# Kernel optimization log

Measured on AMD Instinct MI355X. Metric: run time of the kernel, lower is better.

The kernel has to match this reference:

```python
import jax, jax.numpy as jnp
from jax import lax

D_MODEL = 1024
BATCH = 4
SEQ = 8192
DEPTH = 2

N_EVEN = (DEPTH + 1) // 2
N_ODD = DEPTH // 2
D_FF = 2816
EPS = 1e-6
ROPE_THETA = 500000.0
HEAD_DIM = 64
ROT_DIM = HEAD_DIM // 4
Q_BLOCK = 128
NEG = -1e30
BIG = 1e30

LRU_WIDTH = D_MODEL // 2
LRU_BLOCKS = 8
LRU_BLOCK_DIM = LRU_WIDTH // LRU_BLOCKS
CONV_WIDTH = 4
LRU_C = 8.0
MOBA_HEADS = (D_MODEL // 2) // HEAD_DIM
MOBA_WIDTH = MOBA_HEADS * HEAD_DIM
MOBA_BLOCK = 256
MOBA_TOPK = 3
IN0_WIDTH = 2 * LRU_WIDTH + 3 * MOBA_WIDTH
MIX0_WIDTH = LRU_WIDTH + MOBA_WIDTH

NSA_HEADS = D_MODEL // HEAD_DIM
NSA_KV_GROUPS = 2
NSA_HPG = NSA_HEADS // NSA_KV_GROUPS
CMP_LEN = 32
CMP_STRIDE = 16
SEL_BLOCK = 64
SEL_TOPK = 16
WINDOW = 512
CMP_HIDDEN = 128
NSA_QD = NSA_HEADS * HEAD_DIM
NSA_KVD = NSA_KV_GROUPS * HEAD_DIM
IN1_WIDTH = NSA_QD + 6 * NSA_KVD + 3 * NSA_HEADS
MIX1_WIDTH = NSA_QD


def rmsnorm(x, g):
    xf = x.astype(jnp.float32)
    y = xf * lax.rsqrt(jnp.mean(xf * xf, axis=-1, keepdims=True) + EPS)
    return (y * g.astype(jnp.float32)).astype(x.dtype)


def modulate(h, shift, scale):
    return h * (1.0 + scale[:, None, :]) + shift[:, None, :]


def swiglu(h, w1, w2):
    a, b = jnp.split(h @ w1, 2, axis=-1)
    return (jax.nn.silu(a) * b) @ w2


def rope_partial(x, pos):
    half = ROT_DIM // 2
    freqs = ROPE_THETA ** (-jnp.arange(half, dtype=jnp.float32) * 2.0 / ROT_DIM)
    ang = pos[:, None] * freqs[None, :]
    cos = jnp.cos(ang).astype(x.dtype)
    sin = jnp.sin(ang).astype(x.dtype)
    x1 = x[..., :half]
    x2 = x[..., half:ROT_DIM]
    return jnp.concatenate([x1 * cos - x2 * sin, x2 * cos + x1 * sin, x[..., ROT_DIM:]], axis=-1)


def masked_softmax(logits, mask):
    p = jax.nn.softmax(jnp.where(mask, logits, NEG), axis=-1)
    return jnp.where(mask, p, 0.0)


def causal_depthwise_conv(x, w, b):
    y = lax.conv_general_dilated(x, w[:, None, :], window_strides=(1,),
                                 padding=((CONV_WIDTH - 1, 0),),
                                 dimension_numbers=('NWC', 'WIO', 'NWC'),
                                 feature_group_count=x.shape[-1])
    return y + b


def rg_lru(x, wa, ba, wx, bx, lam):
    B, S, C = x.shape
    xb = x.reshape(B, S, LRU_BLOCKS, LRU_BLOCK_DIM)
    r = jax.nn.sigmoid(jnp.einsum('bsni,nij->bsnj', xb, wa) + ba).reshape(B, S, C)
    i = jax.nn.sigmoid(jnp.einsum('bsni,nij->bsnj', xb, wx) + bx).reshape(B, S, C)
    log_a = -LRU_C * r.astype(jnp.float32) * jax.nn.softplus(-lam.astype(jnp.float32))
    a = jnp.exp(log_a)
    mult = jnp.sqrt(-jnp.expm1(2.0 * log_a))
    bterm = mult * (i * x).astype(jnp.float32)

    def combine(left, right):
        a_l, b_l = left
        a_r, b_r = right
        return a_l * a_r, a_r * b_l + b_r

    _, h = lax.associative_scan(combine, (a, bterm), axis=1)
    return h.astype(x.dtype)


def moba_attention(q, k, v):
    B, H, S, dh = q.shape
    scale = dh ** -0.5
    nb = -(-S // MOBA_BLOCK)
    pad = nb * MOBA_BLOCK - S
    kp = jnp.pad(k, ((0, 0), (0, 0), (0, pad), (0, 0))).reshape(B, H, nb, MOBA_BLOCK, dh)
    vp = jnp.pad(v, ((0, 0), (0, 0), (0, pad), (0, 0))).reshape(B, H, nb, MOBA_BLOCK, dh)
    centroid = jnp.mean(kp.astype(jnp.float32), axis=3)
    t = jnp.arange(S)
    qblk = t // MOBA_BLOCK
    gate = jnp.einsum('bhsd,bhnd->bhsn', q.astype(jnp.float32), centroid)
    past = jnp.arange(nb)[None, :] < qblk[:, None]
    gate = jnp.where(past, gate, -jnp.inf)
    _, top_idx = lax.top_k(gate, min(MOBA_TOPK, nb))
    own = jnp.broadcast_to(qblk[:, None], (B, H, S, 1)).astype(top_idx.dtype)
    sel_idx = jnp.concatenate([top_idx, own], axis=-1)
    sel_valid = jnp.concatenate([top_idx < qblk[:, None], jnp.ones((B, H, S, 1), bool)], axis=-1)

    nq = S // Q_BLOCK

    def to_blocks(a):
        return jnp.moveaxis(a.reshape(B, H, nq, Q_BLOCK, *a.shape[3:]), 2, 0)

    b_ix = jnp.arange(B)[:, None, None, None]
    h_ix = jnp.arange(H)[None, :, None, None]
    offs = jnp.arange(MOBA_BLOCK)

    def step(args):
        qb, idx, valid, t0 = args
        kg = kp[b_ix, h_ix, idx]
        vg = vp[b_ix, h_ix, idx]
        s = jnp.einsum('bhqd,bhqnkd->bhqnk', qb, kg).astype(jnp.float32) * scale
        tq = t0 + jnp.arange(Q_BLOCK)
        kpos = idx[..., None] * MOBA_BLOCK + offs
        mask = valid[..., None] & (kpos <= tq[:, None, None])
        p = masked_softmax(s.reshape(B, H, Q_BLOCK, -1), mask.reshape(B, H, Q_BLOCK, -1)).reshape(s.shape)
        return jnp.einsum('bhqnk,bhqnkd->bhqd', p.astype(v.dtype), vg)

    out = lax.map(step, (to_blocks(q), to_blocks(sel_idx), to_blocks(sel_valid), jnp.arange(nq) * Q_BLOCK))
    return jnp.moveaxis(out, 0, 2).reshape(B, H, S, dh)


def mixer_lru_moba(h, in_w, conv_w, conv_b, wa, ba, wx, bx, lam, out_w, pos):
    B, S, _ = h.shape
    u = h @ in_w
    o1 = LRU_WIDTH
    o2 = 2 * LRU_WIDTH
    x_lru, g_lru, q, k, v = jnp.split(u, [o1, o2, o2 + MOBA_WIDTH, o2 + 2 * MOBA_WIDTH], axis=-1)
    xc = causal_depthwise_conv(x_lru, conv_w, conv_b)
    y_lru = rg_lru(xc, wa, ba, wx, bx, lam) * jax.nn.gelu(g_lru)

    def heads(a):
        return a.reshape(B, S, MOBA_HEADS, HEAD_DIM).transpose(0, 2, 1, 3)

    q = rope_partial(heads(q), pos)
    k = rope_partial(heads(k), pos)
    y_att = moba_attention(q, k, heads(v)).transpose(0, 2, 1, 3).reshape(B, S, MOBA_WIDTH)
    return jnp.concatenate([y_lru, y_att], axis=-1) @ out_w


def compress(kv, pos_emb, w1, w2):
    B, G, S, dh = kv.shape
    c = kv.reshape(B, G, S // CMP_STRIDE, CMP_STRIDE, dh)
    blocks = jnp.concatenate([c[:, :, :-1], c[:, :, 1:]], axis=3)
    nc = blocks.shape[2]
    blocks = (blocks + pos_emb).reshape(B, G, nc, CMP_LEN * dh)
    return jax.nn.gelu(blocks @ w1) @ w2


def mixer_nsa(h, in_w, cmp_pos, cmp_w1, cmp_w2, out_w, pos):
    B, S, _ = h.shape
    G, R, dh = NSA_KV_GROUPS, NSA_HPG, HEAD_DIM
    scale = dh ** -0.5
    u = h @ in_w
    cuts = [NSA_QD + i * NSA_KVD for i in range(7)]
    q, kc, vc, ks, vs, kw, vw, gl = jnp.split(u, cuts, axis=-1)
    q = q.reshape(B, S, G, R, dh).transpose(0, 2, 3, 1, 4)

    def kvh(a):
        return a.reshape(B, S, G, dh).transpose(0, 2, 1, 3)

    q_rope = rope_partial(q, pos)
    kcmp = compress(kvh(kc), cmp_pos[0], cmp_w1[0], cmp_w2[0])
    vcmp = compress(kvh(vc), cmp_pos[1], cmp_w1[1], cmp_w2[1])
    nc = kcmp.shape[2]
    ns = S // SEL_BLOCK
    ks_blocks = rope_partial(kvh(ks), pos).reshape(B, G, ns, SEL_BLOCK, dh)
    vs_blocks = kvh(vs).reshape(B, G, ns, SEL_BLOCK, dh)
    kw_pad = jnp.pad(rope_partial(kvh(kw), pos), ((0, 0), (0, 0), (WINDOW, 0), (0, 0)))
    vw_pad = jnp.pad(kvh(vw), ((0, 0), (0, 0), (WINDOW, 0), (0, 0)))
    gates = jax.nn.sigmoid(gl).reshape(B, S, NSA_HEADS, 3)

    cmp_end = jnp.arange(nc) * CMP_STRIDE + CMP_LEN - 1
    ci = jnp.arange(nc)[:, None] * CMP_STRIDE
    sj = jnp.arange(ns)[None, :] * SEL_BLOCK
    overlap = jnp.clip(jnp.minimum(ci + CMP_LEN, sj + SEL_BLOCK) - jnp.maximum(ci, sj), 0, None).astype(jnp.float32) / CMP_LEN
    n_sel = min(SEL_TOPK, ns)
    b_ix = jnp.arange(B)[:, None, None, None]
    g_ix = jnp.arange(G)[None, :, None, None]
    offs = jnp.arange(SEL_BLOCK)
    jn = jnp.arange(ns)
    nq = S // Q_BLOCK

    def to_blocks(a):
        return jnp.moveaxis(a.reshape(B, G, R, nq, Q_BLOCK, dh), 3, 0)

    def step(args):
        qn, qr, t0 = args
        tq = t0 + jnp.arange(Q_BLOCK)
        s_c = jnp.einsum('bgrqd,bgcd->bgrqc', qn, kcmp).astype(jnp.float32) * scale
        p_c = masked_softmax(s_c, cmp_end[None, :] <= tq[:, None])
        o_c = jnp.einsum('bgrqc,bgcd->bgrqd', p_c.astype(vcmp.dtype), vcmp)
        imp = jnp.einsum('bgrqc,cn->bgqn', p_c, overlap)
        blk_t = tq // SEL_BLOCK
        forced = (jn[None, :] == 0) | (jn[None, :] == blk_t[:, None]) | (jn[None, :] == blk_t[:, None] - 1)
        imp = jnp.where(forced, BIG, imp)
        imp = jnp.where(jn[None, :] <= blk_t[:, None], imp, -jnp.inf)
        _, idx = lax.top_k(imp, n_sel)
        kg = ks_blocks[b_ix, g_ix, idx]
        vg = vs_blocks[b_ix, g_ix, idx]
        s_s = jnp.einsum('bgrqd,bgqnkd->bgrqnk', qr, kg).astype(jnp.float32) * scale
        kpos = idx[..., None] * SEL_BLOCK + offs
        m_s = (kpos <= tq[:, None, None])[:, :, None]
        p_s = masked_softmax(s_s.reshape(B, G, R, Q_BLOCK, -1), m_s.reshape(B, G, 1, Q_BLOCK, -1)).reshape(s_s.shape)
        o_s = jnp.einsum('bgrqnk,bgqnkd->bgrqd', p_s.astype(vg.dtype), vg)
        kwb = lax.dynamic_slice_in_dim(kw_pad, t0, Q_BLOCK + WINDOW, axis=2)
        vwb = lax.dynamic_slice_in_dim(vw_pad, t0, Q_BLOCK + WINDOW, axis=2)
        s_w = jnp.einsum('bgrqd,bgkd->bgrqk', qr, kwb).astype(jnp.float32) * scale
        kpos_w = t0 - WINDOW + jnp.arange(Q_BLOCK + WINDOW)
        diff = tq[:, None] - kpos_w[None, :]
        m_w = (diff >= 0) & (diff < WINDOW) & (kpos_w[None, :] >= 0)
        p_w = masked_softmax(s_w, m_w)
        o_w = jnp.einsum('bgrqk,bgkd->bgrqd', p_w.astype(vwb.dtype), vwb)
        return jnp.stack([o_c, o_s, o_w], axis=-2)

    out = lax.map(step, (to_blocks(q), to_blocks(q_rope), jnp.arange(nq) * Q_BLOCK))
    out = out.transpose(1, 0, 4, 2, 3, 5, 6).reshape(B, S, NSA_HEADS, 3, dh)
    y = jnp.einsum('bshc,bshcd->bshd', gates, out).reshape(B, S, MIX1_WIDTH)
    return y @ out_w


def setup_inputs(seed: int = 0) -> dict:
    key = jax.random.key(seed)
    ks = jax.random.split(key, 24)
    f32 = jnp.float32
    D = D_MODEL

# ... rest of the reference not shown
```

## Files before the change

### kernel.hip

```cpp
#include <hip/hip_runtime.h>
#include <hip/hip_cooperative_groups.h>
#include <stdint.h>
#include <stdio.h>
#include <string.h>
namespace cg = cooperative_groups;

typedef unsigned short u16;
typedef __attribute__((ext_vector_type(8))) short bf16x8;
typedef __attribute__((ext_vector_type(4))) short s16x4;
typedef __attribute__((ext_vector_type(4))) float f32x4;
typedef __attribute__((ext_vector_type(16))) float f32x16;
typedef __attribute__((ext_vector_type(4))) int i32x4;
typedef __attribute__((ext_vector_type(4))) unsigned u32x4;
typedef __attribute__((ext_vector_type(2))) unsigned u32x2;

#define DI __device__ __forceinline__
#define MFMA32(a, b, c) __builtin_amdgcn_mfma_f32_32x32x16_bf16((a), (b), (c), 0, 0, 0)
#define MFMA16(a, b, c) __builtin_amdgcn_mfma_f32_16x16x32_bf16((a), (b), (c), 0, 0, 0)

constexpr int NB = 4, SEQ = 8192, DM = 1024, NT = NB * SEQ, DFF = 2816;
constexpr int IN0 = 2560, IN1 = 1840, IN1P = 2048;
constexpr int NTHR = 512;
constexpr int NJOBS = 32;

// ... 126 lines not shown
  const long lda = td.lda, kts = td.kts, ldb = td.ldb;
  const int nt = td.nt;
#define SA(b, h) (shm + ((b) * 2 + (h)) * HT)
#define SB(b, h) (shm + (4 + (b) * 2 + (h)) * HT)
  unsigned voffA, voffB;
  {
    int r0_, c0_;
    stage_rc<2>(tid * 16, r0_, c0_);
    voffA = (unsigned)(r0_ * (int)lda + c0_);
    voffB = (unsigned)(r0_ * (int)ldb + c0_);
  }
#define STAGE_A(P, hf, kt)                                                                                     \
  do {                                                                                                         \
    _Pragma("unroll") for (int _i = 0; _i < 2; ++_i)                                                           \
      __builtin_amdgcn_global_load_lds((const unsigned*)((ABASE + (long)((hf) * HALF + 64 * _i) * lda + (long)(kt) * kts) + voffA), \
                                       (__attribute__((address_space(3))) unsigned*)((char*)(P) + tid * 16 + _i * 8192), 16, 0, 0); \
  } while (0)
#define STAGE_B(P, hf, kt)                                                                                     \
  do {                                                                                                         \
    _Pragma("unroll") for (int _i = 0; _i < 2; ++_i)                                                           \
      __builtin_amdgcn_global_load_lds((const unsigned*)((BBASE + (long)((hf) * HALF + 64 * _i) * ldb + (long)(kt) * BK) + voffB), \
                                       (__attribute__((address_space(3))) unsigned*)((char*)(P) + tid * 16 + _i * 8192), 16, 0, 0); \
  } while (0)
#define LDA_(dst, b, h)                                    \
  _Pragma("unroll") for (int m = 0; m < 4; ++m)            \
  _Pragma("unroll") for (int k = 0; k < 2; ++k)            \
      dst[m][k] = *(const bf16x8*)((const char*)SA(b, h) + lds_byte<2>(wr * 64 + m * 16 + fr, k * 32 + fq * 8))
#define LDB_(dst, b, h)                                    \
  _Pragma("unroll") for (int n = 0; n < 2; ++n)            \
  _Pragma("unroll") for (int k = 0; k < 2; ++k)            \
      dst[n][k] = *(const bf16x8*)((const char*)SB(b, h) + lds_byte<2>(wc * 32 + n * 16 + fr, k * 32 + fq * 8))
#define MMA_(ai, bj, AT, BT)                                                           \
  do {                                                                                 \
    __builtin_amdgcn_s_setprio(1);                                                     \
    _Pragma("unroll") for (int m = 0; m < 4; ++m)                                      \
    _Pragma("unroll") for (int n = 0; n < 2; ++n)                                      \
    _Pragma("unroll") for (int k = 0; k < 2; ++k)                                      \
        acc[ai][bj][m][n] = MFMA16(AT[m][k], BT[n][k], acc[ai][bj][m][n]);             \
    __builtin_amdgcn_s_setprio(0);                                                     \
  } while (0)
#define WV(n) asm volatile("s_waitcnt vmcnt(" #n ")" ::: "memory")
#define WL(n) asm volatile("s_waitcnt lgkmcnt(" #n ")" ::: "memory")
#define BAR __builtin_amdgcn_s_barrier()
#define SCHED __builtin_amdgcn_sched_barrier(0)
  Acc8 acc;
#pragma unroll
  for (int a = 0; a < 2; ++a)
#pragma unroll
    for (int b = 0; b < 2; ++b)
#pragma unroll
      for (int m = 0; m < 4; ++m)
#pragma unroll
        for (int n = 0; n < 2; ++n) acc[a][b][m][n] = f32x4{0.f, 0.f, 0.f, 0.f};
  bf16x8 At[4][2], B0[2][2], B1[2][2];
  if (first) {
    STAGE_B(SB(0, 0), 0, 0); STAGE_A(SA(0, 0), 0, 0);
    STAGE_B(SB(0, 1), 1, 0); STAGE_A(SA(0, 1), 1, 0);
  }
  if (wr == 1) BAR;
  WV(4); BAR;
  STAGE_B(SB(1, 0), 0, 1); STAGE_A(SA(1, 0), 0, 1); STAGE_B(SB(1, 1), 1, 1);
  WV(6); BAR;
  for (int t = 0; t < nt - 2; t += 2) {
    LDB_(B0, 0, 0); SCHED; LDA_(At, 0, 0); STAGE_A(SA(1, 1), 1, t + 1);
    WL(8); BAR; WL(0); MMA_(0, 0, At, B0); BAR; SCHED;
    LDB_(B1, 0, 1); STAGE_B(SB(0, 0), 0, t + 2);
    BAR; WL(0); MMA_(0, 1, At, B1); BAR;
    LDA_(At, 0, 1); STAGE_A(SA(0, 0), 0, t + 2);
    BAR; WL(0); MMA_(1, 0, At, B0); BAR; SCHED;
    STAGE_B(SB(0, 1), 1, t + 2);
    WV(6); BAR; MMA_(1, 1, At, B1); BAR;
    LDB_(B0, 1, 0); SCHED; LDA_(At, 1, 0); STAGE_A(SA(0, 1), 1, t + 2);
    WL(8); BAR; WL(0); MMA_(0, 0, At, B0); BAR; SCHED;
    LDB_(B1, 1, 1); STAGE_B(SB(1, 0), 0, t + 3);
    BAR; WL(0); MMA_(0, 1, At, B1); BAR;
    LDA_(At, 1, 1); STAGE_A(SA(1, 0), 0, t + 3);
    BAR; WL(0); MMA_(1, 0, At, B0); BAR; SCHED;
    STAGE_B(SB(1, 1), 1, t + 3);
    WV(6); BAR; MMA_(1, 1, At, B1); BAR;
  }
  { LDB_(B0, 0, 0); LDA_(At, 0, 0); STAGE_A(SA(1, 1), 1, nt - 1);
    BAR; WL(0); MMA_(0, 0, At, B0); BAR;
    LDB_(B1, 0, 1); BAR; WL(0); MMA_(0, 1, At, B1); BAR;
    LDA_(At, 0, 1); WV(4); BAR; WL(0); MMA_(1, 0, At, B0); MMA_(1, 1, At, B1); BAR; }
  { LDB_(B0, 1, 0); LDA_(At, 1, 0); WV(2); BAR; WL(0); MMA_(0, 0, At, B0); BAR;
    LDB_(B1, 1, 1); WV(0); BAR; WL(0); MMA_(0, 1, At, B1); BAR;
    LDA_(At, 1, 1); BAR; WL(0); MMA_(1, 0, At, B0); MMA_(1, 1, At, B1); BAR; }
  if (wr == 0) BAR;
  if (has_next) {
    ABASE = tdn.a;
    BBASE = tdn.b;
    STAGE_B(SB(0, 0), 0, 0); STAGE_A(SA(0, 0), 0, 0);
    STAGE_B(SB(0, 1), 1, 0); STAGE_A(SA(0, 1), 1, 0);
  }
  epi(pm, pn, acc, wr, wc, fr, fq);
  asm volatile("s_waitcnt vmcnt(0)" ::: "memory");
  __syncthreads();
#undef SA
#undef SB
#undef STAGE_A
#undef STAGE_B
#undef LDA_
#undef LDB_
#undef MMA_
#undef WV
#undef WL
#undef BAR
#undef SCHED
}

template <class Desc, class Epi>
DI void gemm_phase(int ws, int gx, int gslot, char* shm, int nM, int nN, Desc desc, Epi epi) {
  const int ntiles = nM * nN;
  const int G = gridDim.x, bid = blockIdx.x;
  const bool xcdmap = (G % 8 == 0) && (ntiles % 8 == 0);
  const int per = ntiles / 8, slots = G / 8;
  auto tile_at = [&](int i, int& pm, int& pn) -> bool {
    int t;
    if (xcdmap) {
      int lt = gslot + slots * i;
      if (lt >= per) return false;
      t = gx * per + lt;
    } else {
      t = bid + G * i;
      if (t >= ntiles) return false;
    }
    const int WGM = 8;
    int nig = WGM * nN, gid = t / nig, fm = gid * WGM, gsz = min(nM - fm, WGM);
    pm = fm + ((t % nig) % gsz);
    pn = (t % nig) / gsz;
    return true;
  };
  __syncthreads();
  int pm, pn;
  if (!tile_at(0, pm, pn)) return;
  TileDesc td = desc(pm, pn);
  bool first = true;
  for (int i = 0;; ++i) {
    int pmn = 0, pnn = 0;
    const bool more = tile_at(i + 1, pmn, pnn);
    TileDesc tdn = td;
    if (more) tdn = desc(pmn, pnn);
    gemm_tile(ws, shm, td, epi, pm, pn, first, more, tdn);
    if (!more) break;
    td = tdn; pm = pmn; pn = pnn; first = false;
  }
}

DI float wave_sum(float v) {
  v += shxf<32>(v); v += shxf<16>(v); v += shxf<8>(v); v += shxf<4>(v); v += shxf<2>(v); v += shxf<1>(v);
  return v;
}

DI void norm_phase(int ws, int gx, int gslot, const float* __restrict__ x, u16* __restrict__ h, const float* __restrict__ g, const float* __restrict__ shift,
                   const float* __restrict__ scale  ) {
  const int tid_ = mytid(ws), wid = tid_ >> 6, lane = tid_ & 63;
  const int rbase = gx * (NT / 8) + gslot * (NT / 8 / (gridDim.x / 8)) + wid * (NT / 8 / (gridDim.x / 8) / 8);
  const int rcnt = NT / 8 / (gridDim.x / 8) / 8;
  for (int row = rbase; row < rbase + rcnt; ++row) {
    const float4* xr = (const float4*)(x + (long)row * DM);
    float4 v[4];
    float ss = 0.f;
#pragma unroll
    for (int i = 0; i < 4; ++i) {
      v[i] = xr[lane + 64 * i];
      ss += v[i].x * v[i].x + v[i].y * v[i].y + v[i].z * v[i].z + v[i].w * v[i].w;
    }
    ss = wave_sum(ss);
    const float rs = rsqrtf(ss * (1.f / DM) + 1e-6f);
    const int b = row >> 13;
#pragma unroll
    for (int i = 0; i < 4; ++i) {
      const int c4 = lane + 64 * i;
      const float4 gg = ((const float4*)g)[c4];
      const float4 sc = ((const float4*)(scale + (long)b * 9216))[c4];
      const float4 sh = ((const float4*)(shift + (long)b * 9216))[c4];
      float y0 = v[i].x * rs * gg.x * (1.f + sc.x) + sh.x;
      float y1 = v[i].y * rs * gg.y * (1.f + sc.y) + sh.y;
      float y2 = v[i].z * rs * gg.z * (1.f + sc.z) + sh.z;
      float y3 = v[i].w * rs * gg.w * (1.f + sc.w) + sh.w;
      u32x2 pk = {pack2(y0, y1), pack2(y2, y3)};
      wt64(h + (long)row * DM + c4 * 4, pk);
    }
  }
}

DI void final_norm_phase(int ws, int gx, int gslot, float* __restrict__ x, const float* __restrict__ g) {
  const int tid_ = mytid(ws), wid = tid_ >> 6, lane = tid_ & 63;
  const int rbase = gx * (NT / 8) + gslot * (NT / 8 / (gridDim.x / 8)) + wid * (NT / 8 / (gridDim.x / 8) / 8);
  const int rcnt = NT / 8 / (gridDim.x / 8) / 8;
  for (int row = rbase; row < rbase + rcnt; ++row) {
    float4* xr = (float4*)(x + (long)row * DM);
    float4 v[4];
    float ss = 0.f;
#pragma unroll
    for (int i = 0; i < 4; ++i) {
      v[i] = xr[lane + 64 * i];
      ss += v[i].x * v[i].x + v[i].y * v[i].y + v[i].z * v[i].z + v[i].w * v[i].w;
    }
    ss = wave_sum(ss);
    const float rs = rsqrtf(ss * (1.f / DM) + 1e-6f);
#pragma unroll
    for (int i = 0; i < 4; ++i) {
      const int c4 = lane + 64 * i;
      const float4 gg = ((const float4*)g)[c4];
      float4 o = {v[i].x * rs * gg.x, v[i].y * rs * gg.y, v[i].z * rs * gg.z, v[i].w * rs * gg.w};
      xr[c4] = o;
    }
  }
}

DI void prep_phase(int ws, PP p, char* shm) {
  const int tid = mytid(ws);
  float* fs = (float*)shm;
  const int n_tr = p->ntr_tiles;
  const int n_mod = 2 * 144;
  const int n_cv = 8;
  const int n_rope = 128;
  const int n_misc = 1;
  const int total = n_tr + n_mod + n_cv + n_rope + n_misc;
  for (int it = blockIdx.x; it < total; it += gridDim.x) {
    if (it < n_tr) {
      int j = 0;
      for (int q = 1; q < p->njobs; ++q)
        if (it >= p->jobs[q].tile0) j = q;
      TJob jb;
      jb.src = p->jobs[j].src; jb.dst = p->jobs[j].dst; jb.K = p->jobs[j].K; jb.N = p->jobs[j].N; jb.ldn = p->jobs[j].ldn; jb.perm = p->jobs[j].perm; jb.tile0 = p->jobs[j].tile0; jb.ntn = p->jobs[j].ntn;
      const int lt = it - jb.tile0;
      const int ngn = (jb.ntn + 3) >> 2;
      const int tk = lt / ngn, tg4 = lt % ngn;
      const int k0 = tk * 64;
      float4 v[4][2];
#pragma unroll
      for (int u = 0; u < 4; ++u)
#pragma unroll
        for (int rep = 0; rep < 2; ++rep) {
          const int idx = tid + rep * 512, r = idx >> 4, c4 = idx & 15;
          const int n = (tg4 * 4 + u) * 64 + c4 * 4;
          v[u][rep] = float4{0.f, 0.f, 0.f, 0.f};
          if (tg4 * 4 + u < jb.ntn && n < jb.N) v[u][rep] = *(const float4*)(jb.src + (long)(k0 + r) * jb.ldn + n);
        }
#pragma unroll
      for (int u = 0; u < 4; ++u)
#pragma unroll
        for (int rep = 0; rep < 2; ++rep) {
          const int idx = tid + rep * 512, r = idx >> 4, c4 = idx & 15;
          float* f = fs + u * (64 * 65) + r * 65 + c4 * 4;
          f[0] = v[u][rep].x; f[1] = v[u][rep].y; f[2] = v[u][rep].z; f[3] = v[u][rep].w;
        }
      __syncthreads();
#pragma unroll
      for (int u = 0; u < 4; ++u) {
        if (tg4 * 4 + u < jb.ntn) {
          const int n = tid >> 3, ks = tid & 7;
          float e[8];
#pragma unroll
          for (int q = 0; q < 8; ++q) e[q] = fs[u * (64 * 65) + (ks * 8 + q) * 65 + n];
          int ng = (tg4 * 4 + u) * 64 + n, drow = ng;
          if (jb.perm == 1) {
            int isb = ng >= DFF ? 1 : 0, jj = ng - isb * DFF;
            drow = (jj >> 4) * 32 + isb * 16 + (jj & 15);
          }
          u32x4 pk = {pack2(e[0], e[1]), pack2(e[2], e[3]), pack2(e[4], e[5]), pack2(e[6], e[7])};
          wt128(jb.dst + (long)drow * jb.K + k0 + ks * 8, pk);
        }
      }
      __syncthreads();
    } else if (it < n_tr + n_mod) {
      const int q = it - n_tr, l = q / 144, cg0 = (q % 144) * 64;
      for (int i = tid; i < 4096; i += NTHR) {
        float cv = p->c[i];
        fs[i] = cv / (1.f + __expf(-cv));
      }
      __syncthreads();
      const int col = tid & 63, kg = tid >> 6;
      const float* w = p->mod_w + (long)l * DM * 9216 + cg0 + col;
      float a0 = 0.f, a1 = 0.f, a2 = 0.f, a3 = 0.f;
#pragma unroll 16
      for (int k = kg * 128; k < kg * 128 + 128; ++k) {
        float wv = w[(long)k * 9216];
        a0 += fs[k] * wv;
        a1 += fs[1024 + k] * wv;
        a2 += fs[2048 + k] * wv;
        a3 += fs[3072 + k] * wv;
      }
      __syncthreads();
      float* red = fs;
      red[(kg * 4 + 0) * 64 + col] = a0;
      red[(kg * 4 + 1) * 64 + col] = a1;
      red[(kg * 4 + 2) * 64 + col] = a2;
      red[(kg * 4 + 3) * 64 + col] = a3;
      __syncthreads();
      if (tid < 256) {
        int b = tid >> 6;
        float s = 0.f;
#pragma unroll
        for (int g = 0; g < 8; ++g) s += red[(g * 4 + b) * 64 + col];
        wt32f(p->mod + ((long)l * 4 + b) * 9216 + cg0 + col, s + p->mod_b[(long)l * 9216 + cg0 + col]);
      }
      __syncthreads();
    } else if (it < n_tr + n_mod + n_cv) {
      const int q = it - n_tr - n_mod, kv = q >> 2, n = (q & 3) * 32 + (tid & 31), kg = tid >> 5;
      const float* w1 = p->cmp_w1 + (long)kv * 2048 * 128;
      const float* pe = p->cmp_pos + (long)kv * 2048;
      float a = 0.f;
      for (int k = kg * 128; k < kg * 128 + 128; ++k) a += pe[k] * w1[(long)k * 128 + n];
      fs[kg * 32 + (tid & 31)] = a;
      __syncthreads();
      if (tid < 32) {
        float s = 0.f;
        for (int g = 0; g < 16; ++g) s += fs[g * 32 + tid];
        p->cvec[kv * 128 + (q & 3) * 32 + tid] = s;
      }
      __syncthreads();
    } else if (it < n_tr + n_mod + n_cv + n_rope) {
      const int q = it - n_tr - n_mod - n_cv;
      const int e = q * 512 + tid, pos = e >> 3, i = e & 7;
      const float freq = powf(500000.f, -(float)i * 0.125f);
      const float angf = (float)pos * freq;
      const double ang = (double)angf;
      const double n = rint(ang * 0.15915494309189535);
      double r = fma(-n, 6.283185307179586, ang);
      r = fma(-n, 2.4492935982947064e-16, r);
      const float rf = (float)r;
      p->rope[pos * 16 + i] = cosf(rf);
      p->rope[pos * 16 + 8 + i] = sinf(rf);
    } else {
      if (tid < 512) {
        int bg = tid >> 6, d = tid & 63;
        p->kcmp[((long)bg * 512 + 511) * 64 + d] = 0;
        p->vcmpT[((long)bg * 64 + d) * 512 + 511] = 0;
        p->mcnt[tid] = 0u;
        p->mcnt[512 + tid] = 0u;
        if (tid < 64) { p->ctr[tid] = 0u; p->xcnt[tid] = 0u; }
        p->lbar[tid] = 0u;
      }
    }
  }
}

constexpr int KVS = 72;
constexpr int KVT = 64 * KVS;
constexpr float SCL2 = 0.125f * 1.4426950408889634f;

DI void qk_tile(const u16* Ks, const bf16x8* qf, f32x16* s, int rl, int hh) {
#pragma unroll
  for (int kb = 0; kb < 2; ++kb) {
#pragma unroll
    for (int i = 0; i < 16; ++i) s[kb][i] = 0.f;
#pragma unroll
    for (int ks = 0; ks < 4; ++ks) {
      bf16x8 a = *(const bf16x8*)(Ks + (kb * 32 + rl) * KVS + ks * 16 + hh * 8);
      s[kb] = MFMA32(a, qf[ks], s[kb]);
    }
  }
}
DI void pv_tile(const u16* Vs, const f32x16* s, f32x16* o, int rl, int hh) {
#pragma unroll
  for (int kk = 0; kk < 4; ++kk) {
    const int kb = kk >> 1, i0 = 8 * (kk & 1);
    bf16x8 pf = pack8(s[kb][i0], s[kb][i0 + 1], s[kb][i0 + 2], s[kb][i0 + 3], s[kb][i0 + 4], s[kb][i0 + 5], s[kb][i0 + 6], s[kb][i0 + 7]);
#pragma unroll
// ... 699 lines not shown
    };
    uint32_t pfx = 0;
#pragma unroll 1
    for (int b = 31; b >= 0; --b) {
      const uint32_t cand = pfx | (1u << b);
      int c = 0;
#pragma unroll
      for (int e = 0; e < 8; ++e) c += (key[e] >= cand) ? 1 : 0;
      c = rowsum(c);
      if (c >= 16) pfx = cand;
    }
    int cgt = 0, teq = 0;
#pragma unroll
    for (int e = 0; e < 8; ++e) { cgt += (key[e] > pfx) ? 1 : 0; teq += (key[e] == pfx) ? 1 : 0; }
    cgt = rowsum(cgt);
    int tin = teq;
    tin += __builtin_amdgcn_update_dpp(0, tin, 0x111, 0xF, 0xF, true);
    tin += __builtin_amdgcn_update_dpp(0, tin, 0x112, 0xF, 0xF, true);
    tin += __builtin_amdgcn_update_dpp(0, tin, 0x114, 0xF, 0xF, true);
    tin += __builtin_amdgcn_update_dpp(0, tin, 0x118, 0xF, 0xF, true);
    int run = cgt + tin - teq;
    uint32_t bits = 0;
#pragma unroll
    for (int e = 0; e < 8; ++e) {
      const bool eq = key[e] == pfx;
      const bool sel = (key[e] > pfx) || (eq && run < 16);
      run += eq ? 1 : 0;
      bits |= (sel && (jg * 8 + e) <= blk) ? (1u << e) : 0u;
    }
    selb[tk * 16 + jg] = (unsigned char)bits;
    __syncthreads();
    if (tid < 32) {
      const uint32_t* w = (const uint32_t*)(selb + tid * 16);
      atomicOr(&un[0], w[0]); atomicOr(&un[1], w[1]); atomicOr(&un[2], w[2]); atomicOr(&un[3], w[3]);
    }
    __syncthreads();
    if (tid < 128) {
      const uint32_t u0 = un[0], u1 = un[1], u2 = un[2], u3 = un[3];
      const int w = tid >> 5, bpos = tid & 31;
      const uint32_t uw = w == 0 ? u0 : w == 1 ? u1 : w == 2 ? u2 : u3;
      const int below = (w > 0 ? __popc(u0) : 0) + (w > 1 ? __popc(u1) : 0) + (w > 2 ? __popc(u2) : 0);
      if ((uw >> bpos) & 1u) tl[below + __popc(uw & ((1u << bpos) - 1u))] = tid;
      if (tid == 0) un[4] = __popc(u0) + __popc(u1) + __popc(u2) + __popc(u3);
    }
    __syncthreads();
  }
  {
    const int ntl = (int)un[4];
    const u32x4 ms = *(const u32x4*)(selb + tokl * 16);
    const u16* kb_ = u + (long)b * SEQ * IN1P + 1280 + g * 64;
    const u16* vb_ = p->vt + (long)bg * 64 * SEQ;
    auto tf = [&](int i, const u16*& kp, long& ldk, const u16*& vp, long& ldv) {
      const int j = tl[i];
      kp = kb_ + (long)j * 64 * IN1P; ldk = IN1P;
      vp = vb_ + j * 64; ldv = SEQ;
    };
    float m = -1e30f, l = 0.f;
    auto body = [&](int i, const u16* Ks, const u16* Vs) {
      const int j = tl[i];
      const uint32_t w = j < 32 ? ms[0] : j < 64 ? ms[1] : j < 96 ? ms[2] : ms[3];
      uint32_t vm = ((w >> (j & 31)) & 1u) ? range_mask(j * 64, 0, tok, hh) : 0u;
      if (__ballot(vm != 0) != 0ull) {
        f32x16 s[2];
        qk_tile(Ks, qr, s, rl, hh);
        online_softmax(s, vm, m, l, o);
        pv_tile(Vs, s, o, rl, hh);
      }
    };
    {
      const int ng = (ntl + 3) >> 2;
      const int row = tid >> 3, seg = tid & 7;
      u32x4 kr[4], vr[4];
      auto issue = [&](int g4) {
#pragma unroll
        for (int t = 0; t < 4; ++t) {
          const int idx = g4 * 4 + t;
          if (idx < ntl) {
            const int j = tl[idx];
            kr[t] = *(const u32x4*)(kb_ + ((long)j * 64 + row) * IN1P + seg * 8);
            vr[t] = *(const u32x4*)(vb_ + (long)row * SEQ + j * 64 + seg * 8);
          }
        }
      };
      auto wr = [&](int g4, int buf) {
#pragma unroll
        for (int t = 0; t < 4; ++t) {
          if (g4 * 4 + t < ntl) {
            u16* kd = kvb + (buf * 4 + t) * 2 * KVT;
            *(u32x4*)(kd + row * KVS + seg * 8) = kr[t];
            *(u32x4*)(kd + KVT + row * KVS + seg * 8) = vr[t];
          }
        }
      };
      __syncthreads();
      issue(0);
      wr(0, 0);
      __syncthreads();
#pragma unroll 1
      for (int g4 = 0; g4 < ng; ++g4) {
        if (g4 + 1 < ng) issue(g4 + 1);
#pragma unroll 1
        for (int t = 0; t < 4; ++t) {
          const int idx = g4 * 4 + t;
          if (idx < ntl) {
            const u16* kd = kvb + ((g4 & 1) * 4 + t) * 2 * KVT;
            body(idx, kd, kd + KVT);
          }
        }
        if (g4 + 1 < ng) wr(g4 + 1, (g4 + 1) & 1);
        __syncthreads();
      }
    }
    const float sc = gt[1] / l;
#pragma unroll
    for (int db = 0; db < 2; ++db)
#pragma unroll
      for (int i = 0; i < 16; ++i) { yacc[db][i] += sc * o[db][i]; o[db][i] = 0.f; }
  }
  {
    const int jlo = (t0 > 511 ? t0 - 511 : 0) >> 6, jhi = (t0 + 31) >> 6;
    const u16* kb_ = u + (long)b * SEQ * IN1P + 1536 + g * 64;
    const u16* vb_ = p->vt + (long)(8 + bg) * 64 * SEQ;
    auto tf = [&](int i, const u16*& kp, long& ldk, const u16*& vp, long& ldv) {
      const int j = jlo + i;
      kp = kb_ + (long)j * 64 * IN1P; ldk = IN1P;
      vp = vb_ + j * 64; ldv = SEQ;
    };
    float m = -1e30f, l = 0.f;
    auto body = [&](int i, const u16* Ks, const u16* Vs) {
      const int j = jlo + i;
      const uint32_t vm = range_mask(j * 64, tok - 511, tok, hh);
      if (__ballot(vm != 0) != 0ull) {
        f32x16 s[2];
        qk_tile(Ks, qr, s, rl, hh);
        online_softmax(s, vm, m, l, o);
        pv_tile(Vs, s, o, rl, hh);
      }
    };
    kv_loop(kvb, jhi - jlo + 1, tid, tf, body);
    const float sc = gt[2] / l;
#pragma unroll
    for (int db = 0; db < 2; ++db)
#pragma unroll
      for (int i = 0; i < 16; ++i) yacc[db][i] += sc * o[db][i];
  }
  store_o(p->h + ((long)b * SEQ + tok) * DM + hq * 64, yacc, 1.f, hh);
}

DI void local_barrier(unsigned* ctr, unsigned target, int ws) {
  asm volatile("s_waitcnt vmcnt(0)" ::: "memory");
  __syncthreads();
  if (ws == 0 && lane_id_() == 0) {
    __hip_atomic_fetch_add(ctr, 1u, __ATOMIC_RELAXED, __HIP_MEMORY_SCOPE_AGENT);
    unsigned sp = 0;
    while (__hip_atomic_load(ctr, __ATOMIC_RELAXED, __HIP_MEMORY_SCOPE_AGENT) < target) {
      __builtin_amdgcn_s_sleep(1);
      if (++sp > (1u << 22)) break;
    }
    __builtin_amdgcn_fence(__ATOMIC_ACQUIRE, "agent");
    asm volatile("s_waitcnt vmcnt(0)" ::: "memory");
  }
  __syncthreads();
}

__global__ void __launch_bounds__(NTHR) fwd_kernel(Params pk) {
  __shared__ __attribute__((aligned(1024))) char shm[151552];
  cg::grid_group grid = cg::this_grid();
  const PP p0 = (PP)__builtin_amdgcn_kernarg_segment_ptr();
  const int ws = __builtin_amdgcn_readfirstlane(threadIdx.x >> 6);
  prep_phase(ws, launder_p(p0), shm);
  grid.sync();
  int gx = blockIdx.x & 7, gslot = blockIdx.x >> 3;
  bool loc = false;
  unsigned lep = 0;
  {
    int* cs_ = (int*)(shm + 150024);
    if (ws == 0 && lane_id_() == 0) {
      const unsigned xcc = (unsigned)__builtin_amdgcn_s_getreg((3 << 11) | 20) & 0xFu;
      cs_[0] = (int)xcc;
      cs_[1] = (int)__hip_atomic_fetch_add(p0->xcnt + xcc, 1u, __ATOMIC_RELAXED, __HIP_MEMORY_SCOPE_AGENT);
      unsigned sp = 0, sum = 0;
      bool ok = false;
      for (;;) {
        sum = 0;
        ok = true;
        for (int j = 0; j < 16; ++j) {
          const unsigned c = __hip_atomic_load(p0->xcnt + j, __ATOMIC_RELAXED, __HIP_MEMORY_SCOPE_AGENT);
          sum += c;
          if (j < 8 ? (c != 32u) : (c != 0u)) ok = false;
        }
        if (sum == gridDim.x || ++sp > (1u << 20)) break;
        __builtin_amdgcn_s_sleep(1);
      }
      cs_[2] = (ok && sum == gridDim.x && gridDim.x == 256) ? 1 : 0;
    }
    __syncthreads();
    if (cs_[2]) { gx = cs_[0]; gslot = cs_[1]; loc = true; }
    __syncthreads();
  }
  auto seam = [&]() {
    if (loc) { ++lep; local_barrier(p0->lbar + gx * 64, lep * (gridDim.x >> 3), ws); }
    else grid.sync();
  };
  auto half = [&](const int l, const int s) __attribute__((always_inline)) {
    {
      PP p = launder_p(p0);
      const float* modl = p->mod + (long)l * 4 * 9216;
      const float* xin = (l == 0 && s == 0) ? p->x : p->out;
      norm_phase(ws, gx, gslot, xin, p->h, p->norm_g + (l * 3 + (s == 0 ? 0 : 2)) * DM, modl + (s == 0 ? 0 : 6) * DM, modl + (s == 0 ? 1 : 7) * DM);
      seam();
      p = launder_p(p0);
      {
        const u16* W = p->wt1 + (long)(l * 2 + s) * 5632 * 1024;
        u16* act = p->big;
        auto desc = [&](int pm, int pn) { return TileDesc{p->h + (long)pm * 256 * DM, DM, 64, W + (long)pn * 256 * DM, DM, DM / 64}; };
        auto epi = [&](int pm, int pn, Acc8& acc, int wr, int wc, int fr, int fq) {
#pragma unroll
          for (int ai = 0; ai < 2; ++ai)
#pragma unroll
            for (int bj = 0; bj < 2; ++bj)
#pragma unroll
              for (int m = 0; m < 4; ++m)
                {
                  float v[4];
#pragma unroll
                  for (int j = 0; j < 4; ++j) {
                    float a = acc[ai][bj][m][0][j], b = acc[ai][bj][m][1][j];
                    v[j] = a * __builtin_amdgcn_rcpf(1.f + __expf(-a)) * b;
                  }
                  const long row0 = (long)pm * 256 + ai * 128 + wr * 64 + m * 16 + fq * 4;
                  const int cole = pn * 128 + (bj * 4 + wc) * 16 + (fr & ~1);
                  store_pair_bf16(act + row0 * DFF + cole, DFF, fr & 1, v[0], v[1], v[2], v[3]);
                }
        };
        gemm_phase(ws, gx, gslot, shm, NT / 256, 5632 / 256, desc, epi);
      }
      seam();
      p = launder_p(p0);
      modl = p->mod + (long)l * 4 * 9216;
      xin = (l == 0 && s == 0) ? p->x : p->out;
      {
        const u16* W = p->wt2 + (long)(l * 2 + s) * 1024 * DFF;
        const float* gate = modl + (s == 0 ? 2 : 8) * DM;
        float* xo = p->out;
        auto desc = [&](int pm, int pn) { return TileDesc{p->big + (long)pm * 256 * DFF, DFF, 64, W + (long)pn * 256 * DFF, DFF, DFF / 64}; };
        auto epi = [&](int pm, int pn, Acc8& acc, int wr, int wc, int fr, int fq) {
          const int b = (pm * 256) >> 13;
#pragma unroll
          for (int bj = 0; bj < 2; ++bj)
#pragma unroll
            for (int n = 0; n < 2; ++n) {
              const int col = pn * 256 + bj * 128 + wc * 32 + n * 16 + fr;
              const float gv = 0.5f * gate[(long)b * 9216 + col];
#pragma unroll
              for (int ai = 0; ai < 2; ++ai)
#pragma unroll
                for (int m = 0; m < 4; ++m) {
                  const long row0 = (long)pm * 256 + ai * 128 + wr * 64 + m * 16 + fq * 4;
                  const f32x4 a = acc[ai][bj][m][n];
                  rmw_pair_f32(xo + row0 * DM + (col & ~1), xin + row0 * DM + (col & ~1), DM, col & 1, gv * a[0], gv * a[1], gv * a[2], gv * a[3]);
                  asm volatile("" ::: "memory");
                }
            }
        };
        gemm_phase(ws, gx, gslot, shm, NT / 256, DM / 256, desc, epi);
      }
      seam();
      if (s == 0) {
        p = launder_p(p0);
        modl = p->mod + (long)l * 4 * 9216;
        norm_phase(ws, gx, gslot, p->out, p->h, p->norm_g + (l * 3 + 1) * DM, modl + 3 * DM, modl + 4 * DM);
        seam();
        if (l == 0) {
          p = launder_p(p0);
          {
            u16* uu = p->big;
            u16* vt = p->vt;
            auto desc = [&](int pm, int pn) { return TileDesc{p->h + (long)pm * 256 * DM, DM, 64, p->wtin0 + (long)pn * 256 * DM, DM, DM / 64}; };
            auto epi = [&](int pm, int pn, Acc8& acc, int wr, int wc, int fr, int fq) {
#pragma unroll
              for (int ai = 0; ai < 2; ++ai)
#pragma unroll
                for (int bj = 0; bj < 2; ++bj)
#pragma unroll
                  for (int m = 0; m < 4; ++m)
#pragma unroll
                    for (int n = 0; n < 2; ++n) {
                      const int col = pn * 256 + bj * 128 + wc * 32 + n * 16 + fr;
                      const long row0 = (long)pm * 256 + ai * 128 + wr * 64 + m * 16 + fq * 4;
                      const f32x4 v = acc[ai][bj][m][n];
                      if (col >= 2048) {
                        const int vc = col - 2048, bb = (int)(row0 >> 13), t = (int)(row0 & 8191);
                        u32x2 pk = {pack2(v[0], v[1]), pack2(v[2], v[3])};
                        wt64(vt + ((long)(bb * 8 + (vc >> 6)) * 64 + (vc & 63)) * SEQ + t, pk);
                      } else {
                        store_pair_bf16(uu + row0 * IN0 + (col & ~1), IN0, col & 1, v[0], v[1], v[2], v[3]);
                      }
                    }
            };
            gemm_phase(ws, gx, gslot, shm, NT / 256, IN0 / 256, desc, epi);
          }
          grid.sync();
          p = launder_p(p0);
          kprep0_phase(ws, p, shm);
          p = launder_p(p0);
#pragma unroll 1
          for (int it = grab(ws, p->ctr + 0, shm); it < 512;) {
            const int nx_ = grab_begin(ws, p->ctr + 0);
            lru_item<false>(ws, p, shm, it);
            it = grab_end(ws, nx_, shm);
          }
          grid.sync();
          p = launder_p(p0);
#pragma unroll 1
          for (int it = grab(ws, p->ctr + 1, shm); it < 1024;) {
            const int nx_ = grab_begin(ws, p->ctr + 1);
            moba_gate_item(ws, p, shm, it);
            it = grab_end(ws, nx_, shm);
          }
          grid.sync();
          p = launder_p(p0);
          moba_gather_phase(ws, p, shm);
          p = launder_p(p0);
#pragma unroll 1
          for (int it = grab(ws, p->ctr + 3, shm); it < 512;) {
            const int nx_ = grab_begin(ws, p->ctr + 3);
            lru_item<true>(ws, p, shm, it);
            it = grab_end(ws, nx_, shm);
          }
          grid.sync();
          p = launder_p(p0);
#pragma unroll 1
          for (int it = grab(ws, p->ctr + 4, shm); it < 1024;) {
            const int nx_ = grab_begin(ws, p->ctr + 4);
            moba_own_item(ws, p, shm, it);
            it = grab_end(ws, nx_, shm);
          }
          grid.sync();
        }
        if (l == 1) {
          p = launder_p(p0);
          {
            u16* uu = p->big;
            u16* vt = p->vt;
            auto desc = [&](int pm, int pn) { return TileDesc{p->h + (long)pm * 256 * DM, DM, 64, p->wtin1 + (long)pn * 256 * DM, DM, DM / 64}; };
            auto epi = [&](int pm, int pn, Acc8& acc, int wr, int wc, int fr, int fq) {
#pragma unroll
              for (int ai = 0; ai < 2; ++ai)
#pragma unroll
                for (int bj = 0; bj < 2; ++bj) {
                  const int c64 = (pn * 256 + bj * 128 + wc * 32) >> 6;
                  const bool isv = (c64 == 22 || c64 == 23 || c64 == 26 || c64 == 27);
#pragma unroll
                  for (int m = 0; m < 4; ++m)
#pragma unroll
                    for (int n = 0; n < 2; ++n) {
                      const int col = pn * 256 + bj * 128 + wc * 32 + n * 16 + fr;
                      const long row0 = (long)pm * 256 + ai * 128 + wr * 64 + m * 16 + fq * 4;
                      const f32x4 v = acc[ai][bj][m][n];
                      if (isv) {
                        const int bb = (int)(row0 >> 13), t = (int)(row0 & 8191);
                        const int which = c64 >= 26 ? 1 : 0, gg = c64 & 1;
                        u32x2 pk = {pack2(v[0], v[1]), pack2(v[2], v[3])};
                        wt64(vt + ((long)(which * 8 + bb * 2 + gg) * 64 + (col & 63)) * SEQ + t, pk);
                      } else if (col < IN1) {
                        store_pair_bf16(uu + row0 * IN1P + (col & ~1), IN1P, col & 1, v[0], v[1], v[2], v[3]);
                      }
                    }
                }
            };
            gemm_phase(ws, gx, gslot, shm, NT / 256, IN1P / 256, desc, epi);
          }
          grid.sync();
          p = launder_p(p0);
          rope1_phase(ws, p);
          p = launder_p(p0);
          {
            float* pq = p->pq;
            auto desc = [&](int pm, int pn) {
              const int kv = pm >> 4, rr = pm & 15, bg = rr >> 1, j0 = (rr & 1) * 256;
              return TileDesc{p->big + ((long)(bg >> 1) * SEQ + 16 * j0) * IN1P + 1024 + kv * 128 + (bg & 1) * 64, 16 * IN1P, IN1P,
                              p->wtcmp + (long)kv * 256 * 1024, 1024, 16};
            };
            auto epi = [&](int pm, int pn, Acc8& acc, int wr, int wc, int fr, int fq) {
#pragma unroll
              for (int ai = 0; ai < 2; ++ai)
#pragma unroll
                for (int bj = 0; bj < 2; ++bj)
#pragma unroll
                  for (int m = 0; m < 4; ++m)
#pragma unroll
                    for (int n = 0; n < 2; ++n)
#pragma unroll
                      for (int j = 0; j < 4; ++j)
                        wt32f(pq + ((long)pm * 256 + ai * 128 + wr * 64 + m * 16 + fq * 4 + j) * 256 + bj * 128 + wc * 32 + n * 16 + fr, acc[ai][bj][m][n][j]);
            };
            gemm_phase(ws, gx, gslot, shm, 32, 1, desc, epi);
          }
          seam();
          p = launder_p(p0);
          cmpfin_phase(ws, gx, gslot, p, shm);
          grid.sync();
          p = launder_p(p0);
#pragma unroll 1
          for (int it = grab(ws, p->ctr + 5, shm); it < 2048;) {
            const int nx_ = grab_begin(ws, p->ctr + 5);
            nsa_item(ws, p, shm, it);
            it = grab_end(ws, nx_, shm);
          }
          grid.sync();
        }
        {
          p = launder_p(p0);
          modl = p->mod + (long)l * 4 * 9216;
          const u16* W = l == 0 ? p->wtout0 : p->wtout1;
          const float* gate = modl + 5 * DM;
          float* xo = p->out;
          auto desc = [&](int pm, int pn) { return TileDesc{p->h + (long)pm * 256 * DM, DM, 64, W + (long)pn * 256 * DM, DM, DM / 64}; };
          auto epi = [&](int pm, int pn, Acc8& acc, int wr, int wc, int fr, int fq) {
            const int b = (pm * 256) >> 13;
#pragma unroll
            for (int bj = 0; bj < 2; ++bj)
#pragma unroll
              for (int n = 0; n < 2; ++n) {
                const int col = pn * 256 + bj * 128 + wc * 32 + n * 16 + fr;
                const float gv = gate[(long)b * 9216 + col];
#pragma unroll
                for (int ai = 0; ai < 2; ++ai)
#pragma unroll
                  for (int m = 0; m < 4; ++m) {
                    const long row0 = (long)pm * 256 + ai * 128 + wr * 64 + m * 16 + fq * 4;
                    const f32x4 a = acc[ai][bj][m][n];
                    rmw_pair_f32(xo + row0 * DM + (col & ~1), xo + row0 * DM + (col & ~1), DM, col & 1, gv * a[0], gv * a[1], gv * a[2], gv * a[3]);
                    asm volatile("" ::: "memory");
                  }
              }
          };
          gemm_phase(ws, gx, gslot, shm, NT / 256, DM / 256, desc, epi);
          seam();
        }
      }
    }
  };
  half(0, 0);
  half(0, 1);
  half(1, 0);
  half(1, 1);
  { PP p = launder_p(p0); final_norm_phase(ws, gx, gslot, p->out, p->fng); }
}

extern "C" void kernel_launch(void* const* d_in, const int* in_sizes, int n_in, void* d_out, int out_size, void* d_ws, size_t ws_size,
                              hipStream_t stream) {
  Params p;
  memset(&p, 0, sizeof(p));
  const float** fp = (const float**)&p.x;
  for (int i = 0; i < 22; ++i) fp[i] = (const float*)d_in[i];
  p.out = (float*)d_out;
  char* ws = (char*)d_ws;
  size_t off = 0;
  auto take = [&](size_t bytes) { char* r = ws + off; off += (bytes + 255) & ~(size_t)255; return r; };
  p.wt1 = (u16*)take((size_t)4 * 5632 * 1024 * 2);
  p.wt2 = (u16*)take((size_t)4 * 1024 * DFF * 2);
  p.wtin0 = (u16*)take((size_t)IN0 * 1024 * 2);
  p.wtout0 = (u16*)take((size_t)1024 * 1024 * 2);
  p.wtin1 = (u16*)take((size_t)IN1P * 1024 * 2);
  p.wtout1 = (u16*)take((size_t)1024 * 1024 * 2);
  p.wtcmp = (u16*)take((size_t)2 * 256 * 1024 * 2);
  p.wat = (u16*)take((size_t)2 * 8 * 64 * 64 * 2);
  p.mod = (float*)take((size_t)2 * 4 * 9216 * 4);
  p.rope = (float*)take((size_t)SEQ * 16 * 4);
  p.cvec = (float*)take(2 * 128 * 4);
  p.cent = (float*)take((size_t)4 * 8 * 32 * 64 * 4);
  p.lrusum = (float*)take((size_t)4 * 128 * 512 * 2 * 4);
  p.pq = (float*)take((size_t)2 * 4096 * 256 * 4);
  p.h = (u16*)take((size_t)NT * 1024 * 2);
  p.big = (u16*)take((size_t)NT * DFF * 2);
  p.vt = (u16*)take((size_t)NT * 512 * 2);
  p.kcmp = (u16*)take((size_t)8 * 512 * 64 * 2);
  p.vcmpT = (u16*)take((size_t)8 * 512 * 64 * 2);
  p.mcnt = (unsigned*)take(1024 * 4);
  p.ctr = (unsigned*)take(64 * 4);
  p.xcnt = (unsigned*)take(64 * 4);
  p.lbar = (unsigned*)take(8 * 64 * 4);
// ... 36 lines not shown
```

Measured before the change: 4.951 ms.

## Replace grid syncs with counter-based phase signals and batch norm rows

Replaces several full grid.sync barriers in the layer-0 LRU/MoBA section with split signal/wait counters, so that blocks can begin the next independent phase before all blocks finish the previous one. The MoBA gather phase is moved after the second LRU pass. The RMSNorm phases are also merged into one routine that hoists the gain/scale/shift vectors and processes four rows per iteration to raise memory-level parallelism. The new ordering depends on the phase dependencies being right, and the counters at ctr+16..19 must be reset between calls.

Result: no change. 4.882 ms (-1.4%).

```diff
diff --git a/kernel.hip b/kernel.hip
--- a/kernel.hip
+++ b/kernel.hip
@@ -302,62 +302,67 @@
   return v;
 }
 
-DI void norm_phase(int ws, int gx, int gslot, const float* __restrict__ x, u16* __restrict__ h, const float* __restrict__ g, const float* __restrict__ shift,
-                   const float* __restrict__ scale  ) {
+DI void norm_rows4(int ws, int gx, int gslot, const float* x, u16* __restrict__ h, float* xout, const float* __restrict__ g,
+                   const float* __restrict__ shift, const float* __restrict__ scale, bool fin) {
   const int tid_ = mytid(ws), wid = tid_ >> 6, lane = tid_ & 63;
   const int rbase = gx * (NT / 8) + gslot * (NT / 8 / (gridDim.x / 8)) + wid * (NT / 8 / (gridDim.x / 8) / 8);
   const int rcnt = NT / 8 / (gridDim.x / 8) / 8;
-  for (int row = rbase; row < rbase + rcnt; ++row) {
-    const float4* xr = (const float4*)(x + (long)row * DM);
-    float4 v[4];
-    float ss = 0.f;
-#pragma unroll
-    for (int i = 0; i < 4; ++i) {
-      v[i] = xr[lane + 64 * i];
-      ss += v[i].x * v[i].x + v[i].y * v[i].y + v[i].z * v[i].z + v[i].w * v[i].w;
-    }
-    ss = wave_sum(ss);
-    const float rs = rsqrtf(ss * (1.f / DM) + 1e-6f);
-    const int b = row >> 13;
-#pragma unroll
-    for (int i = 0; i < 4; ++i) {
-      const int c4 = lane + 64 * i;
-      const float4 gg = ((const float4*)g)[c4];
+  const int b = rbase >> 13;
+  float4 mul[4], add[4];
+#pragma unroll
+  for (int i = 0; i < 4; ++i) {
+    const int c4 = lane + 64 * i;
+    const float4 gg = ((const float4*)g)[c4];
+    if (fin) {
+      mul[i] = gg;
+      add[i] = float4{0.f, 0.f, 0.f, 0.f};
+    } else {
       const float4 sc = ((const float4*)(scale + (long)b * 9216))[c4];
-      const float4 sh = ((const float4*)(shift + (long)b * 9216))[c4];
-      float y0 = v[i].x * rs * gg.x * (1.f + sc.x) + sh.x;
-      float y1 = v[i].y * rs * gg.y * (1.f + sc.y) + sh.y;
-      float y2 = v[i].z * rs * gg.z * (1.f + sc.z) + sh.z;
-      float y3 = v[i].w * rs * gg.w * (1.f + sc.w) + sh.w;
-      u32x2 pk = {pack2(y0, y1), pack2(y2, y3)};
-      wt64(h + (long)row * DM + c4 * 4, pk);
-    }
-  }
-}
-
+      mul[i] = float4{gg.x * (1.f + sc.x), gg.y * (1.f + sc.y), gg.z * (1.f + sc.z), gg.w * (1.f + sc.w)};
+      add[i] = ((const float4*)(shift + (long)b * 9216))[c4];
+    }
+  }
+#pragma unroll 1
+  for (int r = 0; r < rcnt; r += 4) {
+    float4 v[4][4];
+    float rs[4];
+#pragma unroll
+    for (int q = 0; q < 4; ++q) {
+      const float4* xr = (const float4*)(x + (long)(rbase + r + q) * DM);
+#pragma unroll
+      for (int i = 0; i < 4; ++i) v[q][i] = xr[lane + 64 * i];
+    }
+#pragma unroll
+    for (int q = 0; q < 4; ++q) {
+      float a = 0.f;
+#pragma unroll
+      for (int i = 0; i < 4; ++i) a += v[q][i].x * v[q][i].x + v[q][i].y * v[q][i].y + v[q][i].z * v[q][i].z + v[q][i].w * v[q][i].w;
+      rs[q] = rsqrtf(wave_sum(a) * (1.f / DM) + 1e-6f);
+    }
+#pragma unroll
+    for (int q = 0; q < 4; ++q) {
+      const long row = rbase + r + q;
+#pragma unroll
+      for (int i = 0; i < 4; ++i) {
+        const int c4 = lane + 64 * i;
+        const float y0 = v[q][i].x * rs[q] * mul[i].x + add[i].x, y1 = v[q][i].y * rs[q] * mul[i].y + add[i].y;
+        const float y2 = v[q][i].z * rs[q] * mul[i].z + add[i].z, y3 = v[q][i].w * rs[q] * mul[i].w + add[i].w;
+        if (fin) {
+          ((float4*)(xout + row * DM))[c4] = float4{y0, y1, y2, y3};
+        } else {
+          u32x2 pk = {pack2(y0, y1), pack2(y2, y3)};
+          wt64(h + row * DM + c4 * 4, pk);
+        }
+      }
+    }
+  }
+}
+DI void norm_phase(int ws, int gx, int gslot, const float* __restrict__ x, u16* __restrict__ h, const float* __restrict__ g, const float* __restrict__ shift,
+                   const float* __restrict__ scale  ) {
+  norm_rows4(ws, gx, gslot, x, h, nullptr, g, shift, scale, false);
+}
 DI void final_norm_phase(int ws, int gx, int gslot, float* __restrict__ x, const float* __restrict__ g) {
-  const int tid_ = mytid(ws), wid = tid_ >> 6, lane = tid_ & 63;
-  const int rbase = gx * (NT / 8) + gslot * (NT / 8 / (gridDim.x / 8)) + wid * (NT / 8 / (gridDim.x / 8) / 8);
-  const int rcnt = NT / 8 / (gridDim.x / 8) / 8;
-  for (int row = rbase; row < rbase + rcnt; ++row) {
-    float4* xr = (float4*)(x + (long)row * DM);
-    float4 v[4];
-    float ss = 0.f;
-#pragma unroll
-    for (int i = 0; i < 4; ++i) {
-      v[i] = xr[lane + 64 * i];
-      ss += v[i].x * v[i].x + v[i].y * v[i].y + v[i].z * v[i].z + v[i].w * v[i].w;
-    }
-    ss = wave_sum(ss);
-    const float rs = rsqrtf(ss * (1.f / DM) + 1e-6f);
-#pragma unroll
-    for (int i = 0; i < 4; ++i) {
-      const int c4 = lane + 64 * i;
-      const float4 gg = ((const float4*)g)[c4];
-      float4 o = {v[i].x * rs * gg.x, v[i].y * rs * gg.y, v[i].z * rs * gg.z, v[i].w * rs * gg.w};
-      xr[c4] = o;
-    }
-  }
+  norm_rows4(ws, gx, gslot, x, nullptr, x, g, g, g, true);
 }
 
 DI void prep_phase(int ws, PP p, char* shm) {
@@ -1363,6 +1368,28 @@
   __syncthreads();
   if (ws == 0 && lane_id_() == 0) {
     __hip_atomic_fetch_add(ctr, 1u, __ATOMIC_RELAXED, __HIP_MEMORY_SCOPE_AGENT);
+    unsigned sp = 0;
+    while (__hip_atomic_load(ctr, __ATOMIC_RELAXED, __HIP_MEMORY_SCOPE_AGENT) < target) {
+      __builtin_amdgcn_s_sleep(1);
+      if (++sp > (1u << 22)) break;
+    }
+    __builtin_amdgcn_fence(__ATOMIC_ACQUIRE, "agent");
+    asm volatile("s_waitcnt vmcnt(0)" ::: "memory");
+  }
+  __syncthreads();
+}
+
+DI void phase_signal(unsigned* ctr, int ws) {
+  asm volatile("s_waitcnt vmcnt(0)" ::: "memory");
+  __syncthreads();
+  if (ws == 0 && lane_id_() == 0) {
+    __builtin_amdgcn_fence(__ATOMIC_RELEASE, "agent");
+    asm volatile("s_waitcnt vmcnt(0)" ::: "memory");
+    __hip_atomic_fetch_add(ctr, 1u, __ATOMIC_RELAXED, __HIP_MEMORY_SCOPE_AGENT);
+  }
+}
+DI void phase_wait(unsigned* ctr, unsigned target, int ws) {
+  if (ws == 0 && lane_id_() == 0) {
     unsigned sp = 0;
     while (__hip_atomic_load(ctr, __ATOMIC_RELAXED, __HIP_MEMORY_SCOPE_AGENT) < target) {
       __builtin_amdgcn_s_sleep(1);
@@ -1514,6 +1541,7 @@
           grid.sync();
           p = launder_p(p0);
           kprep0_phase(ws, p, shm);
+          phase_signal(p0->ctr + 16, ws);
           p = launder_p(p0);
 #pragma unroll 1
           for (int it = grab(ws, p->ctr + 0, shm); it < 512;) {
@@ -1521,7 +1549,8 @@
             lru_item<false>(ws, p, shm, it);
             it = grab_end(ws, nx_, shm);
           }
-          grid.sync();
+          phase_signal(p0->ctr + 17, ws);
+          phase_wait(p0->ctr + 16, gridDim.x, ws);
           p = launder_p(p0);
 #pragma unroll 1
           for (int it = grab(ws, p->ctr + 1, shm); it < 1024;) {
@@ -1529,9 +1558,8 @@
             moba_gate_item(ws, p, shm, it);
             it = grab_end(ws, nx_, shm);
           }
-          grid.sync();
-          p = launder_p(p0);
-          moba_gather_phase(ws, p, shm);
+          phase_signal(p0->ctr + 18, ws);
+          phase_wait(p0->ctr + 17, gridDim.x, ws);
           p = launder_p(p0);
 #pragma unroll 1
           for (int it = grab(ws, p->ctr + 3, shm); it < 512;) {
@@ -1539,7 +1567,11 @@
             lru_item<true>(ws, p, shm, it);
             it = grab_end(ws, nx_, shm);
           }
-          grid.sync();
+          phase_wait(p0->ctr + 18, gridDim.x, ws);
+          p = launder_p(p0);
+          moba_gather_phase(ws, p, shm);
+          phase_signal(p0->ctr + 19, ws);
+          phase_wait(p0->ctr + 19, gridDim.x, ws);
           p = launder_p(p0);
 #pragma unroll 1
           for (int it = grab(ws, p->ctr + 4, shm); it < 1024;) {
```
